# Kernel optimization log

Hardware: AMD Instinct MI355X
Metric: run time of the kernel (lower is better)

## Reference

```python
import math
import jax, jax.numpy as jnp
from jax import lax
import numpy as np

D_MODEL = 1024
BATCH = 32
SEQ = 2048
DEPTH = 4

GRID_W = 64
CTX_LEN = 256
N_EVEN = (DEPTH + 1) // 2
N_ODD = DEPTH // 2
D_FF = 4 * D_MODEL
Q_BLOCK = 128
ROPE_THETA = 10000.0
RMS_EPS = 1e-6
N_MOD = 6

HEAD_DIM = 64
DIFF_QK_DIM = HEAD_DIM
DIFF_V_DIM = 2 * HEAD_DIM
DIFF_HEADS = (D_MODEL // 2) // DIFF_V_DIM
DIFF_SCALE = DIFF_QK_DIM ** -0.5
GQA_DIM = HEAD_DIM
GQA_Q_HEADS = (D_MODEL // 2) // GQA_DIM
GQA_KV_HEADS = 2
GQA_GROUP = GQA_Q_HEADS // GQA_KV_HEADS
GQA_SCALE = GQA_DIM ** -0.5
AB_SPLITS = (DIFF_HEADS * 2 * DIFF_QK_DIM, DIFF_HEADS * 2 * DIFF_QK_DIM, DIFF_HEADS * DIFF_V_DIM,
             GQA_Q_HEADS * GQA_DIM, GQA_KV_HEADS * GQA_DIM, GQA_KV_HEADS * GQA_DIM)
AB_IN_W = sum(AB_SPLITS)
AB_OUT_W = DIFF_HEADS * DIFF_V_DIM + GQA_Q_HEADS * GQA_DIM
MLA_NOPE = 64
MLA_ROPE = 32
MLA_QK_DIM = MLA_NOPE + MLA_ROPE
MLA_V = 64
MLA_HEADS = D_MODEL // MLA_V
MLA_Q_RANK = D_MODEL // 2
MLA_KV_RANK = D_MODEL // 4
MLA_SPLITS = (MLA_Q_RANK, MLA_KV_RANK, MLA_ROPE)
MLA_IN_W = sum(MLA_SPLITS)
MLA_OUT_W = MLA_HEADS * MLA_V
MLA_SCALE = MLA_QK_DIM ** -0.5


def rmsnorm(x, g):
    xf = x.astype(jnp.float32)
    y = xf * lax.rsqrt(jnp.mean(xf * xf, axis=-1, keepdims=True) + RMS_EPS)
    return (y * g.astype(jnp.float32)).astype(x.dtype)


def modulate(h, shift, scale):
    return h * (1 + scale) + shift


def lambda_init(layer):
    return 0.8 - 0.6 * math.exp(-0.3 * layer)


def split_cols(t, widths):
    idx = np.cumsum(widths)[:-1].tolist()
    return jnp.split(t, idx, axis=-1)


def axial_rope(n_tokens, rot_dim):
    rows = n_tokens // GRID_W
    n_freq = rot_dim // 4
    inv_freq = ROPE_THETA ** (-jnp.arange(n_freq, dtype=jnp.float32) / n_freq)
    row = jnp.repeat(jnp.arange(rows, dtype=jnp.float32), GRID_W)
    col = jnp.tile(jnp.arange(GRID_W, dtype=jnp.float32), rows)
    ang = jnp.concatenate([row[:, None] * inv_freq, col[:, None] * inv_freq], axis=-1)
    return jnp.cos(ang), jnp.sin(ang)


def apply_rope(x, cos, sin):
    half = x.shape[-1] // 2
    x1, x2 = x[..., :half], x[..., half:]
    cos, sin = cos.astype(x.dtype), sin.astype(x.dtype)
    return jnp.concatenate([x1 * cos - x2 * sin, x2 * cos + x1 * sin], axis=-1)


def blockwise(fn, q):
    *lead, n_q, d = q.shape
    nb = n_q // Q_BLOCK
    qb = jnp.moveaxis(q.reshape(*lead, nb, Q_BLOCK, d), -3, 0)
    ob = jnp.moveaxis(lax.map(fn, qb), 0, -3)
    return ob.reshape(*ob.shape[:-3], n_q, ob.shape[-1])


def gqa_attend(q, k, v, scale):
    s = jnp.einsum('bhgqd,bhkd->bhgqk', q, k).astype(jnp.float32) * scale
    p = jax.nn.softmax(s, axis=-1).astype(v.dtype)
    return jnp.einsum('bhgqk,bhkd->bhgqd', p, v)


def diff_attend(q, k, v, lam):
    s = jnp.einsum('bhmqd,bhmkd->bhmqk', q, k).astype(jnp.float32) * DIFF_SCALE
    p = jax.nn.softmax(s, axis=-1)
    a = (p[:, :, 0] - lam * p[:, :, 1]).astype(v.dtype)
    return jnp.einsum('bhqk,bhkd->bhqd', a, v)


def prefix_attention(attend, q_lat, k_lat, v_lat, q_ctx, k_ctx, v_ctx, compute_ctx):
    k_all = jnp.concatenate([k_ctx, k_lat], axis=-2)
    v_all = jnp.concatenate([v_ctx, v_lat], axis=-2)
    out_lat = blockwise(lambda qb: attend(qb, k_all, v_all), q_lat)
    out_ctx = attend(q_ctx, k_ctx, v_ctx) if compute_ctx else None
    return out_lat, out_ctx


def diff_gqa_mixer(h_lat, h_ctx, rope, w_in, w_out, diff_qk_norm, diff_lambda, diff_subln,
                   gqa_qk_norm, lam_init, compute_ctx):
    def project(h, rope_cs):
        b, n, _ = h.shape
        aq, ak, av, bq, bk, bv = split_cols(h @ w_in, AB_SPLITS)
        aq = rmsnorm(aq.reshape(b, n, DIFF_HEADS, 2, DIFF_QK_DIM).transpose(0, 2, 3, 1, 4), diff_qk_norm[0])
        ak = rmsnorm(ak.reshape(b, n, DIFF_HEADS, 2, DIFF_QK_DIM).transpose(0, 2, 3, 1, 4), diff_qk_norm[1])
        av = av.reshape(b, n, DIFF_HEADS, DIFF_V_DIM).transpose(0, 2, 1, 3)
        bq = rmsnorm(bq.reshape(b, n, GQA_KV_HEADS, GQA_GROUP, GQA_DIM).transpose(0, 2, 3, 1, 4), gqa_qk_norm[0])
        bk = rmsnorm(bk.reshape(b, n, GQA_KV_HEADS, GQA_DIM).transpose(0, 2, 1, 3), gqa_qk_norm[1])
        bv = bv.reshape(b, n, GQA_KV_HEADS, GQA_DIM).transpose(0, 2, 1, 3)
        if rope_cs is not None:
            cos, sin = rope_cs
            aq, ak, bq, bk = (apply_rope(t, cos, sin) for t in (aq, ak, bq, bk))
        return aq, ak, av, bq, bk, bv

    aq, ak, av, bq, bk, bv = project(h_lat, rope)
    caq, cak, cav, cbq, cbk, cbv = project(h_ctx, None)
    lq1, lk1, lq2, lk2 = diff_lambda.astype(jnp.float32)
    lam = jnp.exp(jnp.sum(lq1 * lk1)) - jnp.exp(jnp.sum(lq2 * lk2)) + lam_init
    a_lat, a_ctx = prefix_attention(lambda q, k, v: diff_attend(q, k, v, lam),
                                    aq, ak, av, caq, cak, cav, compute_ctx)
    b_lat, b_ctx = prefix_attention(lambda q, k, v: gqa_attend(q, k, v, GQA_SCALE),
                                    bq, bk, bv, cbq, cbk, cbv, compute_ctx)

    def merge(a, bo):
        bsz, _, n, _ = a.shape
        a = (rmsnorm(a, diff_subln) * (1.0 - lam_init)).transpose(0, 2, 1, 3).reshape(bsz, n, DIFF_HEADS * DIFF_V_DIM)
        bo = bo.transpose(0, 3, 1, 2, 4).reshape(bsz, n, GQA_Q_HEADS * GQA_DIM)
        return jnp.concatenate([a, bo], axis=-1) @ w_out

    y_ctx = merge(a_ctx, b_ctx) if compute_ctx else None
    return merge(a_lat, b_lat), y_ctx


def mla_mixer(h_lat, h_ctx, rope, w_in, q_norm, w_q_up, kv_norm, w_kv_up, qk_norm, w_out, compute_ctx):
    def project(h, rope_cs):
        b, n, _ = h.shape
        q_c, kv_c, k_r = split_cols(h @ w_in, MLA_SPLITS)
        q = (rmsnorm(q_c, q_norm) @ w_q_up).reshape(b, n, MLA_HEADS, MLA_QK_DIM).transpose(0, 2, 1, 3)
        kv = (rmsnorm(kv_c, kv_norm) @ w_kv_up).reshape(b, n, MLA_HEADS, MLA_NOPE + MLA_V).transpose(0, 2, 1, 3)
        k_nope, v = kv[..., :MLA_NOPE], kv[..., MLA_NOPE:]
        k_rope = jnp.broadcast_to(k_r[:, None], (b, MLA_HEADS, n, MLA_ROPE))
        k = jnp.concatenate([k_nope, k_rope], axis=-1)
        q = rmsnorm(q, qk_norm[0])
        k = rmsnorm(k, qk_norm[1])
        if rope_cs is not None:
            cos, sin = rope_cs
            q = jnp.concatenate([q[..., :MLA_NOPE], apply_rope(q[..., MLA_NOPE:], cos, sin)], axis=-1)
            k = jnp.concatenate([k[..., :MLA_NOPE], apply_rope(k[..., MLA_NOPE:], cos, sin)], axis=-1)
        return q[:, :, None], k, v

    q, k, v = project(h_lat, rope)
    cq, ck, cv = project(h_ctx, None)
    o_lat, o_ctx = prefix_attention(lambda qq, kk, vv: gqa_attend(qq, kk, vv, MLA_SCALE),
                                    q, k, v, cq, ck, cv, compute_ctx)

    def out(o):
        bsz, _, _, n, _ = o.shape
        return o[:, :, 0].transpose(0, 2, 1, 3).reshape(bsz, n, MLA_OUT_W) @ w_out

    y_ctx = out(o_ctx) if compute_ctx else None
    return out(o_lat), y_ctx


def sqrelu_mlp(h, w1, w2):
    return jnp.square(jax.nn.relu(h @ w1)) @ w2


def setup_inputs(seed: int = 0) -> dict:
    key = jax.random.key(seed)
    ks = jax.random.split(key, 23)
    f32 = jnp.float32

    def w(k, shape, fan_in, gain=1.0):
        return jax.random.normal(k, shape, f32) * (gain * fan_in ** -0.5)

    def g(k, shape):
        return 1.0 + 0.02 * jax.random.normal(k, shape, f32)

    return {
        'x': jax.random.normal(ks[0], (BATCH, SEQ, D_MODEL), f32),
        'c': jax.random.normal(ks[1], (BATCH, D_MODEL), f32),
        'ctx': jax.random.normal(ks[2], (BATCH, CTX_LEN, D_MODEL), f32),
        'c_ctx': jax.random.normal(ks[3], (D_MODEL,), f32),
        'ada_w': w(ks[4], (DEPTH, D_MODEL, N_MOD * D_MODEL), D_MODEL, 0.5),
        'ada_b': 0.02 * jax.random.normal(ks[5], (DEPTH, N_MOD * D_MODEL), f32),
        'norm_mix': g(ks[6], (DEPTH, D_MODEL)),
        'norm_mlp': g(ks[7], (DEPTH, D_MODEL)),
        'mlp_w1': w(ks[8], (DEPTH, D_MODEL, D_FF), D_MODEL),
        'mlp_w2': w(ks[9], (DEPTH, D_FF, D_MODEL), D_FF),
        'ab_w_in': w(ks[10], (N_EVEN, D_MODEL, AB_IN_W), D_MODEL),
        'ab_w_out': w(ks[11], (N_EVEN, AB_OUT_W, D_MODEL), AB_OUT_W),
        'diff_qk_norm': g(ks[12], (N_EVEN, 2, DIFF_QK_DIM)),
        'diff_lambda': 0.1 * jax.random.normal(ks[13], (N_EVEN, 4, DIFF_QK_DIM), f32),
        'diff_subln': g(ks[14], (N_EVEN, DIFF_V_DIM)),
        'gqa_qk_norm': g(ks[15], (N_EVEN, 2, GQA_DIM)),
        'mla_w_in': w(ks[16], (N_ODD, D_MODEL, MLA_IN_W), D_MODEL),
        'mla_q_norm': g(ks[17], (N_ODD, MLA_Q_RANK)),
        'mla_w_q_up': w(ks[18], (N_ODD, MLA_Q_RANK, MLA_HEADS * MLA_QK_DIM), MLA_Q_RANK),
        'mla_kv_norm': g(ks[19], (N_ODD, MLA_KV_RANK)),
        'mla_w_kv_up': w(ks[20], (N_ODD, MLA_KV_RANK, MLA_HEADS * (MLA_NOPE + MLA_V)), MLA_KV_RANK),
        'mla_qk_norm': g(ks[21], (N_ODD, 2, MLA_QK_DIM)),
        'mla_w_out': w(ks[22], (N_ODD, MLA_OUT_W, D_MODEL), MLA_OUT_W),
    }


def reference(x, c, ctx, c_ctx, ada_w, ada_b, norm_mix, norm_mlp, mlp_w1, mlp_w2,
              ab_w_in, ab_w_out, diff_qk_norm, diff_lambda, diff_subln, gqa_qk_norm,
              mla_w_in, mla_q_norm, mla_w_q_up, mla_kv_norm, mla_w_kv_up, mla_qk_norm, mla_w_out):
    n_lat = x.shape[1]
    rope_hd = axial_rope(n_lat, HEAD_DIM)
# ... rest of the reference not shown
```

## Files before the change

kernel.hip:

```cpp
#include <hip/hip_runtime.h>
#include <hip/hip_cooperative_groups.h>
#include <cstdio>
#include <cstdint>
#include <cmath>
namespace cg = cooperative_groups;
__device__ __forceinline__ int fresh_lane() { int m1 = -1; asm volatile("" : "+s"(m1)); return __builtin_amdgcn_mbcnt_hi(m1, __builtin_amdgcn_mbcnt_lo(m1, 0)); }
namespace pg8 {
#define PG8_LAS __attribute__((address_space(3)))
typedef unsigned short bf16_t;
typedef short bf16x8 __attribute__((ext_vector_type(8)));
typedef float f32x4 __attribute__((ext_vector_type(4)));
typedef unsigned u32x4 __attribute__((ext_vector_type(4)));
constexpr int BM = 256, BK = 64, HALF = 128, HTB = HALF * BK * 2  , STAGE_BYTES = 8 * HTB, NXCD = 8, WGM = 8;

__host__ __device__ __forceinline__ int lds_byte(int r, int c) { const int st = (r >> 4) * 2 + (c >> 5), rr = r & 15, cc = c & 31, ob = rr * 64 + cc * 2; return st * 1024 + (ob ^ (((ob >> 9) & 1) << 5)); }
__host__ __device__ __forceinline__ void stage_rc(int b, int& R, int& C) { const int st = b / 1024, sb = b % 1024, swz = sb ^ (((sb >> 9) & 1) << 5); R = (st >> 1) * 16 + swz / 64; C = (st & 1) * 32 + (swz % 64) / 2; }
__host__ __device__ __forceinline__ int perm32(int rho) { const int n = rho >> 4, i = rho & 15; return 8 * (i >> 2) + 4 * n + (i & 3); }

struct Unit { int pm, pn; };
struct Gemm { const bf16_t* A; const bf16_t* Bt; int M, N, K; };

struct StaticOrder {
    int nM, nN, nwg, G, c, rev;
    __host__ __device__ void init(int M, int N, int G_, int c_) { nM = M / BM; nN = N / BM; nwg = nM * nN; G = G_; c = c_; rev = 0; }
// ... 746 lines not shown
        __syncthreads();
    }
#define AT_BODY(HASNEXT, C0, C1, N0, N1, TT) do { const int t = (TT); \
        if (PIPE) { if (HASNEXT) AT_KFRAGS((t + 1) & 1); } else AT_KFRAGS(t & 1); \
        AT_VFRAGS(vfa, 0, t & 1); \
        __builtin_amdgcn_sched_barrier(0); \
        if (!PIPE) AT_QKM(C0, C1); \
        float ls = 0.f; \
        _Pragma("unroll") for (int r = 0; r < 16; ++r) { C0[r] = __builtin_amdgcn_exp2f(C0[r]); C1[r] = __builtin_amdgcn_exp2f(C1[r]); ls += C0[r] + C1[r]; } \
        lsum += ls; \
        { u32x4 w; \
          w.x = cvtpk_nv(C0[0], C0[1]); w.y = cvtpk_nv(C0[2], C0[3]); w.z = cvtpk_nv(C0[4], C0[5]); w.w = cvtpk_nv(C0[6], C0[7]); pf[0] = __builtin_bit_cast(bf16x8, w); \
          w.x = cvtpk_nv(C0[8], C0[9]); w.y = cvtpk_nv(C0[10], C0[11]); w.z = cvtpk_nv(C0[12], C0[13]); w.w = cvtpk_nv(C0[14], C0[15]); pf[1] = __builtin_bit_cast(bf16x8, w); \
          w.x = cvtpk_nv(C1[0], C1[1]); w.y = cvtpk_nv(C1[2], C1[3]); w.z = cvtpk_nv(C1[4], C1[5]); w.w = cvtpk_nv(C1[6], C1[7]); pf[2] = __builtin_bit_cast(bf16x8, w); \
          w.x = cvtpk_nv(C1[8], C1[9]); w.y = cvtpk_nv(C1[10], C1[11]); w.z = cvtpk_nv(C1[12], C1[13]); w.w = cvtpk_nv(C1[14], C1[15]); pf[3] = __builtin_bit_cast(bf16x8, w); } \
        if (PIPE && (HASNEXT)) AT_QKM(N0, N1); \
        if (NV == 16) { __builtin_amdgcn_sched_barrier(0); AT_VFRAGS(kf, 8, t & 1); __builtin_amdgcn_sched_barrier(0); __builtin_amdgcn_s_setprio(1); AT_PVM(vfa, 0); AT_PVM(kf, 8); __builtin_amdgcn_s_setprio(0); } \
        else { __builtin_amdgcn_s_setprio(1); AT_PVM(vfa, 0); __builtin_amdgcn_s_setprio(0); } \
        if (PIPE) { if (t + 2 < ntiles) AT_WRITEK(t & 1); if (t + 1 < ntiles) AT_WRITEV((t + 1) & 1); if (t + 3 < ntiles) AT_LOADK(t + 3); if (t + 2 < ntiles) AT_LOADV(t + 2); } \
        else { if (t + 1 < ntiles) { AT_WRITEK((t + 1) & 1); AT_WRITEV((t + 1) & 1); } if (t + 2 < ntiles) { AT_LOADK(t + 2); AT_LOADV(t + 2); } } \
        __syncthreads(); \
    } while (0)
    int tt = 0;
    if (PIPE) {
        for (; tt < ntiles - 2; tt += 2) { AT_BODY(true, p0, p1, n0, n1, tt); AT_BODY(true, n0, n1, p0, p1, tt + 1); }
        AT_BODY(true, p0, p1, n0, n1, tt); AT_BODY(false, n0, n1, p0, p1, tt + 1);
    } else {
        if (TPB2) {
#define AT_SUB(slot) do { AT_KFRAGS(slot); AT_VFRAGS(vfa, 0, slot); __builtin_amdgcn_sched_barrier(0); AT_QKM(p0, p1); \
            float ls = 0.f; _Pragma("unroll") for (int r = 0; r < 16; ++r) { p0[r] = __builtin_amdgcn_exp2f(p0[r]); p1[r] = __builtin_amdgcn_exp2f(p1[r]); ls += p0[r] + p1[r]; } lsum += ls; \
            { u32x4 w; \
              w.x = cvtpk_nv(p0[0], p0[1]); w.y = cvtpk_nv(p0[2], p0[3]); w.z = cvtpk_nv(p0[4], p0[5]); w.w = cvtpk_nv(p0[6], p0[7]); pf[0] = __builtin_bit_cast(bf16x8, w); \
              w.x = cvtpk_nv(p0[8], p0[9]); w.y = cvtpk_nv(p0[10], p0[11]); w.z = cvtpk_nv(p0[12], p0[13]); w.w = cvtpk_nv(p0[14], p0[15]); pf[1] = __builtin_bit_cast(bf16x8, w); \
              w.x = cvtpk_nv(p1[0], p1[1]); w.y = cvtpk_nv(p1[2], p1[3]); w.z = cvtpk_nv(p1[4], p1[5]); w.w = cvtpk_nv(p1[6], p1[7]); pf[2] = __builtin_bit_cast(bf16x8, w); \
              w.x = cvtpk_nv(p1[8], p1[9]); w.y = cvtpk_nv(p1[10], p1[11]); w.z = cvtpk_nv(p1[12], p1[13]); w.w = cvtpk_nv(p1[14], p1[15]); pf[3] = __builtin_bit_cast(bf16x8, w); } \
            __builtin_amdgcn_s_setprio(1); AT_PVM(vfa, 0); __builtin_amdgcn_s_setprio(0); } while (0)
            for (int pp = 0; 2 * pp < ntiles; ++pp) { const int sb = (pp & 1) * 2;
                AT_SUB(sb); AT_SUB(sb + 1);
                if (2 * pp + 2 < ntiles) { AT_WRITEK(sb ^ 2); AT_WRITEV(sb ^ 2); AT_WRITEKB((sb ^ 2) + 1); AT_WRITEVB((sb ^ 2) + 1); }
                if (2 * pp + 4 < ntiles) { AT_LOADK(2 * pp + 4); AT_LOADV(2 * pp + 4); AT_LOADKB(2 * pp + 5); AT_LOADVB(2 * pp + 5); }
                __syncthreads();
            }
#undef AT_SUB
        } else
        for (; tt < ntiles; ++tt) AT_BODY(true, p0, p1, p0, p1, tt);
    }
#undef AT_BODY
#undef AT_LOADK
#undef AT_LOADV
#undef AT_WRITEK
#undef AT_WRITEV
#undef AT_KFRAGS
#undef AT_QKM
#undef AT_VFRAGS
#undef AT_PVM
}
template <int NDB>
__device__ __forceinline__ void attn_store(bf16* ATT, int row0, int col0, const f32x16 (&o)[NDB], float inv, int lane) {
    const int i = lane & 31, hh = lane >> 5; bf16* rp = ATT + (size_t)(row0 + i) * D + col0 + 4 * hh;
#pragma unroll
    for (int db = 0; db < NDB; ++db)
#pragma unroll
        for (int g4 = 0; g4 < 4; ++g4) { u32x2 w; w.x = pk2(o[db][4 * g4] * inv, o[db][4 * g4 + 1] * inv); w.y = pk2(o[db][4 * g4 + 2] * inv, o[db][4 * g4 + 3] * inv);
            *(u32x2*)(rp + 32 * db + 8 * g4) = w; }
}

#define XB_TMO      128
#define XB_XCNT(j)  (256  + 64 * (j))
#define XB_XSUB(j)  (1280 + 64 * (j))
#define XB_XGEN(j)  (2304 + 64 * (j))
#define XB_TOP      3328
#define XB_TOPGEN   3392
#define XCD_BAR_WORDS 3456
#define XB_SPIN_CAP (1u << 18)

__device__ __forceinline__ unsigned xb_ld(unsigned* p)              { return __hip_atomic_load(p, __ATOMIC_RELAXED, __HIP_MEMORY_SCOPE_AGENT); }
__device__ __forceinline__ unsigned xb_add(unsigned* p, unsigned v) { return __hip_atomic_fetch_add(p, v, __ATOMIC_RELAXED, __HIP_MEMORY_SCOPE_AGENT); }
__device__ __forceinline__ unsigned xb_xcc_id() { return (unsigned)__builtin_amdgcn_s_getreg((3 << 11) | 20) & 0xFu; }
#define XB_SPIN(cond, bar) do { unsigned _sp = 0; while (cond) { __builtin_amdgcn_s_sleep(1); \
    if ((++_sp & 255u) == 0u) { if (xb_ld(&(bar)[XB_TMO])) break; if (_sp > XB_SPIN_CAP) { atomicAdd(&(bar)[XB_TMO], 1u); break; } } } } while (0)

struct XcdBarrier {
    unsigned* bar; unsigned x;
    volatile LAS unsigned* st;
};

__device__ __forceinline__ XcdBarrier xcd_barrier_post(unsigned* bar, volatile LAS unsigned* st) {
    XcdBarrier b; b.bar = bar; b.x = xb_xcc_id(); b.st = st;
    if (threadIdx.x == 0) (void)xb_add(&bar[XB_XCNT(b.x)], 1u);
    return b;
}
__device__ __forceinline__ void xcd_barrier_complete(unsigned* bar, unsigned x, unsigned& nloc, unsigned& nx) {
    const unsigned G = gridDim.x * gridDim.y * gridDim.z;
    unsigned sum, cnt, mine, sp = 0u;
    for (;;) {
        sum = 0u; cnt = 0u; mine = 0u;
#pragma unroll
        for (unsigned j = 0; j < 16; ++j) { const unsigned c = xb_ld(&bar[XB_XCNT(j)]); sum += c; cnt += (c > 0u) ? 1u : 0u; mine = (j == x) ? c : mine; }
        if (sum == G) break;
        __builtin_amdgcn_s_sleep(1);
        if ((++sp & 255u) == 0u) { if (xb_ld(&bar[XB_TMO])) break; if (sp > XB_SPIN_CAP) { atomicAdd(&bar[XB_TMO], 1u); break; } }
    }
    nloc = mine > 0u ? mine : 1u; nx = cnt > 0u ? cnt : 1u;
}

__device__ __forceinline__ void xcd_barrier(const XcdBarrier& b, const int wave_s) {
    asm volatile("s_waitcnt vmcnt(0)" ::: "memory");
    __syncthreads();
    if (wave_s == 0 && fresh_lane() == 0) {
        unsigned* bar = b.bar; asm volatile("" : "+s"(bar));
        __builtin_amdgcn_s_waitcnt(0);
        unsigned nloc = b.st[0], nx = b.st[1];
        if (nloc == 0u) { xcd_barrier_complete(bar, b.x, nloc, nx); b.st[0] = nloc; b.st[1] = nx; }
        const unsigned old = xb_add(&bar[XB_XSUB(b.x)], 1u);
        const unsigned gen = old / nloc;
        if (old + 1u == (gen + 1u) * nloc) {
            __builtin_amdgcn_fence(__ATOMIC_RELEASE, "agent");
            asm volatile("s_waitcnt vmcnt(0)" ::: "memory");
            const unsigned og = xb_add(&bar[XB_TOP], 1u);
            const unsigned tg = og / nx;
            if (og + 1u == (tg + 1u) * nx) xb_add(&bar[XB_TOPGEN], 1u);
            else XB_SPIN(xb_ld(&bar[XB_TOPGEN]) == tg, bar);
            __builtin_amdgcn_fence(__ATOMIC_ACQUIRE, "agent");
            xb_add(&bar[XB_XGEN(b.x)], 1u);
            asm volatile("s_waitcnt vmcnt(0)" ::: "memory");
        } else {
            XB_SPIN(xb_ld(&bar[XB_XGEN(b.x)]) == gen, bar);
            __builtin_amdgcn_fence(__ATOMIC_ACQUIRE, "agent");
            asm volatile("s_waitcnt vmcnt(0)" ::: "memory");
        }
    }
    __syncthreads();
}

__device__ __forceinline__ int grab_unit(unsigned* ctr, volatile LAS unsigned* slot, int wave_s) {
    if (wave_s == 0 && fresh_lane() == 0) *slot = __hip_atomic_fetch_add(ctr, 1u, __ATOMIC_RELAXED, __HIP_MEMORY_SCOPE_AGENT);
    __syncthreads();
    const unsigned v = *slot;
    __syncthreads();
    return __builtin_amdgcn_readfirstlane((int)v);
}
__device__ __forceinline__ unsigned ticket_issue(unsigned* ctr, int wave_s, bool& mine) {
    mine = (wave_s == 0) && (fresh_lane() == 0); unsigned v = 0u;
    if (mine) v = __hip_atomic_fetch_add(ctr, 1u, __ATOMIC_RELAXED, __HIP_MEMORY_SCOPE_AGENT);
    return v;
}
__device__ __forceinline__ int ticket_publish(unsigned v, bool mine, volatile LAS unsigned* slot) {
    if (mine) *slot = v;
    __syncthreads();
    const unsigned r = *slot;
    __syncthreads();
    return __builtin_amdgcn_readfirstlane((int)r);
}
struct Args { const float* in[23]; float* out; unsigned char* ws; };

__global__ void __launch_bounds__(NTHR, 2) mega_fwd(Args args) {
    extern __shared__ __attribute__((aligned(16))) unsigned char lds_raw[];
    LAS unsigned char* lds = (LAS unsigned char*)lds_raw;
    cg::grid_group grid = cg::this_grid();
    const int wave_s = __builtin_amdgcn_readfirstlane(threadIdx.x >> 6);
    if (threadIdx.x < 16) ((LAS unsigned*)(lds + MISC_OFF))[threadIdx.x] = 0u;
    __syncthreads();
    const XcdBarrier xbar = xcd_barrier_post((unsigned*)(args.ws + WS_CTL), (volatile LAS unsigned*)(lds + MISC_OFF));
    const int G = gridDim.x, bx = blockIdx.x; const int vcu = (G % 8 == 0) ? (bx % 8) * (G / 8) + bx / 8 : bx;
    const int NGW = G * NWAVES;
    unsigned char* ws = args.ws;
    const float* x_in = args.in[0]; const float* c_in = args.in[1]; const float* ctx_in = args.in[2]; const float* cctx_in = args.in[3];
    const float* ada_w = args.in[4]; const float* ada_b = args.in[5]; const float* norm_mix = args.in[6]; const float* norm_mlp = args.in[7];
    float* MOD = (float*)(ws + WS_MOD); float* XCTX = (float*)(ws + WS_XCTX); bf16* H = (bf16*)(ws + WS_H); unsigned char* RG = ws + WS_R;
    float* XLAT = args.out;

    {   const int tid = threadIdx.x, lane = tid & 63, wave = __builtin_amdgcn_readfirstlane(tid >> 6);
        const bool split = G >= 96; const int NGW = split ? (G - 48) * NWAVES : G * NWAVES; const int gw = split ? ((bx >= 48) ? (bx - 48) * NWAVES + wave : NGW + wave) : bx * NWAVES + wave;
        if (bx < 48) {
            LAS float* S = (LAS float*)lds;
            for (int idx = tid; idx < 33 * 1024; idx += NTHR) { const int b = idx >> 10, k = idx & 1023; const float cv = (b < 32) ? c_in[b * 1024 + k] : cctx_in[k]; S[idx] = cv / (1.0f + __expf(-cv)); }
            __syncthreads();
            for (int item = bx; item < 48; item += G) {
                const int L = item / 12, col = (item % 12) * 512 + wave * 64 + lane; const float* wp = ada_w + (size_t)L * 1024 * 6144 + col;
                float acc[33];
#pragma unroll
                for (int b = 0; b < 33; ++b) acc[b] = 0.f;
                float wn[16];
#pragma unroll
                for (int e = 0; e < 16; ++e) wn[e] = wp[(size_t)e * 6144];
                for (int kb = 0; kb < 1024; kb += 16) {
                    float wc[16];
#pragma unroll
                    for (int e = 0; e < 16; ++e) wc[e] = wn[e];
                    if (kb + 16 < 1024) {
#pragma unroll
                        for (int e = 0; e < 16; ++e) wn[e] = wp[(size_t)(kb + 16 + e) * 6144]; }
#pragma unroll
                    for (int q4 = 0; q4 < 4; ++q4)
#pragma unroll
                        for (int b = 0; b < 33; ++b) { const f32x4 s = *(const LAS f32x4*)(S + b * 1024 + kb + 4 * q4); acc[b] += (s.x * wc[4 * q4] + s.y * wc[4 * q4 + 1]) + (s.z * wc[4 * q4 + 2] + s.w * wc[4 * q4 + 3]); }
                }
                const float bias = ada_b[L * 6144 + col];
#pragma unroll
                for (int b = 0; b < 33; ++b) MOD[((size_t)L * 33 + b) * 6144 + col] = acc[b] + bias;
            }
            __syncthreads();
        }
        LAS float* scr = (LAS float*)(lds + wave * 16384); int cur = 0;
        if (gw < NGW) {
        for (int i2 = 0; i2 < 2; ++i2) {
            unsigned char* we = ws + WS_W + (size_t)i2 * 8 * MiB; bf16* WinM = (bf16*)we; bf16* WinV = (bf16*)(we + 3584 * 1024); bf16* Wout = (bf16*)(we + 5 * MiB);
            const float* win = args.in[10] + (size_t)i2 * 1024 * 2304;
            xpose_seg(win, 1024, 2304, 0, 1024, false, WinM, 0, scr, gw, NGW, cur, lane);
            xpose_seg(win, 1024, 2304, 1536, 640, false, WinM, 1024, scr, gw, NGW, cur, lane);
            xpose_seg(win, 1024, 2304, 1024, 512, false, WinV, 0, scr, gw, NGW, cur, lane);
            xpose_seg(win, 1024, 2304, 2176, 128, false, WinV, 512, scr, gw, NGW, cur, lane);
            zero_rows(WinM, 1024, 1664, 128, gw, NGW, lane); zero_rows(WinV, 1024, 640, 128, gw, NGW, lane);
            xpose_seg(args.in[11] + (size_t)i2 * 1024 * 1024, 1024, 1024, 0, 1024, false, Wout, 0, scr, gw, NGW, cur, lane);
            unsigned char* wo = ws + WS_W + 16 * MiB + (size_t)i2 * 8 * MiB; bf16* MWin = (bf16*)wo; bf16* MQup = (bf16*)(wo + 2 * MiB); bf16* MKn = (bf16*)(wo + 3584 * 1024); bf16* MV = (bf16*)(wo + 4 * MiB); bf16* MWout = (bf16*)(wo + 4608 * 1024);
            xpose_seg(args.in[16] + (size_t)i2 * 1024 * 800, 1024, 800, 0, 800, false, MWin, 0, scr, gw, NGW, cur, lane);
            zero_rows(MWin, 1024, 800, 224, gw, NGW, lane);
            xpose_seg(args.in[18] + (size_t)i2 * 512 * 1536, 512, 1536, 0, 1536, false, MQup, 0, scr, gw, NGW, cur, lane);
            xpose_seg(args.in[20] + (size_t)i2 * 256 * 2048, 256, 2048, 0, 1024, true, MKn, 0, scr, gw, NGW, cur, lane);
            xpose_seg(args.in[20] + (size_t)i2 * 256 * 2048, 256, 2048, 64, 1024, true, MV, 0, scr, gw, NGW, cur, lane);
            xpose_seg(args.in[22] + (size_t)i2 * 1024 * 1024, 1024, 1024, 0, 1024, false, MWout, 0, scr, gw, NGW, cur, lane);
        }
        for (int L = 0; L < 4; ++L) {
            unsigned char* wm = ws + WS_W + 32 * MiB + (size_t)L * 16 * MiB;
            xpose_seg(args.in[8] + (size_t)L * 1024 * 4096, 1024, 4096, 0, 4096, false, (bf16*)wm, 0, scr, gw, NGW, cur, lane);
            xpose_seg(args.in[9] + (size_t)L * 4096 * 1024, 4096, 1024, 0, 1024, false, (bf16*)(wm + 8 * MiB), 0, scr, gw, NGW, cur, lane);
        }
        }
    }
    if (__builtin_expect(args.ws == nullptr, 0)) grid.sync();
    xcd_barrier(xbar, wave_s);
    {
        float* MOD = (float*)(ws + WS_MOD); bf16* SHB = (bf16*)(ws + WS_SHB); float* SSQ1 = (float*)(ws + WS_SSQ); float* SSQ2 = SSQ1 + 131072;
        const int lane = fresh_lane(); const int gw = vcu * NWAVES + wave_s;
        for (int idx = gw; idx < 264; idx += NGW) { const int L = idx / 66, rem = idx % 66, w = rem / 33, b = rem % 33;
            const float* src = MOD + ((size_t)L * 33 + b) * 6144 + (w ? 3072 : 0); bf16* dst = SHB + ((size_t)(2 * L + w) * 256 + b) * 1024;
#pragma unroll
            for (int j = 0; j < 4; ++j) { const f32x4 v = *(const f32x4*)(src + 256 * j + 4 * lane); u32x2 o; o.x = pk2(v.x, v.y); o.y = pk2(v.z, v.w); *(u32x2*)(dst + 256 * j + 4 * lane) = o; } }
        prep_phase(x_in, ctx_in, norm_mix, MOD, 1024, (bf16*)(ws + WS_H), SSQ1, vcu, NGW, wave_s);
        zero_f32(SSQ2, R, vcu, NGW, wave_s);
        zero_f32((float*)(ws + WS_SSQM), 262144, vcu, NGW, wave_s);
    }
    xcd_barrier(xbar, wave_s);
    {
        pg8::Gemm g{(const bf16*)(ws + WS_SHB), (const bf16*)(ws + WS_W), 2048, 256, 1024}; pg8::ShwOrder S{G, bx}; pg8::EpiShw E{(float*)(ws + WS_SHW)};
        pg8::gemm_phase<pg8::EpiShw, pg8::ShwOrder, true, true>(lds, g, S, E, wave_s);
    }
    xcd_barrier(xbar, wave_s);

    const int G0 = G, bx0 = bx, vcu0 = vcu; int dir = 0;
    for (int L = 0; L < 4; ++L) {
        int G = G0, bx = bx0, vcu = vcu0; asm volatile("" : "+s"(G), "+s"(bx), "+s"(vcu)); const int NGW = G * NWAVES;
        const __attribute__((address_space(4))) Args* ap = (const __attribute__((address_space(4))) Args*)__builtin_amdgcn_kernarg_segment_ptr(); asm volatile("" : "+s"(ap));
        unsigned char* ws = ap->ws; float* XLAT = ap->out; const float* x_in = ap->in[0]; const float* ctx_in = ap->in[2]; const float* norm_mix = ap->in[6]; const float* norm_mlp = ap->in[7];
        float* MOD = (float*)(ws + WS_MOD); float* XCTX = (float*)(ws + WS_XCTX); bf16* H = (bf16*)(ws + WS_H); unsigned char* RG = ws + WS_R;
        const int i2 = L >> 1; const bool last = (L == 3);
        const float* modl = MOD + (size_t)L * 33 * 6144;
        const float* xl = (L == 0) ? x_in : XLAT; const float* xc = (L == 0) ? ctx_in : XCTX;
        float* SSQ1 = (float*)(ws + WS_SSQ); float* SSQ2 = SSQ1 + 131072; const float* SHWin = (const float*)(ws + WS_SHW) + (size_t)L * 33 * 8192; const float* SHW1 = SHWin + 33 * 4096;
        const int Ln = (L < 3) ? L + 1 : 3;
        bf16* ATT;
        if ((L & 1) == 0) {
            unsigned char* we = ws + WS_W + (size_t)i2 * 8 * MiB; const bf16* WinM = (const bf16*)we; const bf16* WinV = (const bf16*)(we + 3584 * 1024); const bf16* Wout = (const bf16*)(we + 5 * MiB);
            bf16* RAW = (bf16*)RG; bf16* VT = (bf16*)(RG + 252 * MiB); ATT = (bf16*)(RG + 576 * MiB);
            {   pg8::Gemm g{H, WinM, R, 1792, 1024}; pg8::StaticOrder S; S.init(R, 1792, G, bx); S.rev = dir; pg8::EpiEvenIn E{RAW, SSQ1, SHWin, ap->in[12] + i2 * 128 + 64, ap->in[15] + i2 * 128 + 64};
                pg8::gemm_phase<pg8::EpiEvenIn, pg8::StaticOrder, true, true>(lds, g, S, E, wave_s); }
            {   pg8::Gemm g{WinV, H, 768, R, 1024}; pg8::StaticOrder S; S.init(768, R, G, bx); S.rev = dir; pg8::EpiVT<true> E{VT, 768, SSQ1, SHWin + 1792, 2560, 1.0f / 1024.0f};
                pg8::gemm_phase<pg8::EpiVT<true>, pg8::StaticOrder, true, true>(lds, g, S, E, wave_s); }
            { xcd_barrier(xbar, wave_s); dir ^= 1; }
            {
                const int lane = fresh_lane(), wave = wave_s;
                const float* lamp = ap->in[13] + i2 * 256;
                const float lam_init = 0.8f - 0.6f * __expf(-0.3f * (float)L);
                const float lam_v = __expf(wave_sum(lamp[lane] * lamp[64 + lane], lane)) - __expf(wave_sum(lamp[128 + lane] * lamp[192 + lane], lane)) + lam_init;
                const float lam = __builtin_bit_cast(float, __builtin_amdgcn_readfirstlane(__builtin_bit_cast(int, lam_v)));
                const float* subln = ap->in[14] + i2 * 128;
                const int nlat_d = 1024, nctx_d = 128, nlat_g = 2048, nctx_g = 256;
#ifndef NO_DIFF
                unsigned* ctrs = (unsigned*)(ws + WS_CTL) + 3584 + 8 * L; volatile LAS unsigned* slot = (volatile LAS unsigned*)(lds + MISC_OFF) + 8;
                for (int u = grab_unit(ctrs, slot, wave_s); u < nlat_d + nctx_d; ) { bool tk_mine; const unsigned tk_next = ticket_issue(ctrs, wave_s, tk_mine);
                    int b, h, row0, nt;
                    if (u < nlat_d) { const int ur = dir ? (nlat_d - 1 - u) : u; const int qb = ur & 7; h = (ur >> 3) & 3; b = ur >> 5; row0 = b * 2048 + qb * 256 + wave * 32; nt = 36; }
                    else { const int uu = u - nlat_d; h = uu & 3; b = uu >> 2; row0 = NLAT + b * 256 + wave * 32; nt = 4; }
                    f32x16 o[4]; float l;
                    const bf16* vt = VT + ((size_t)b * 768 + h * 128) * KV;
                    attn_pass<64, 128, false>(lds, RAW + (size_t)row0 * RAWP + (h * 2) * 64, RAWP, RAW + (size_t)(NLAT + b * 256) * RAWP + 512 + (h * 2) * 64, RAW + (size_t)(b * 2048) * RAWP + 512 + (h * 2) * 64, RAWP, vt, nt, ap->in[12] + i2 * 128, row0, 0.125f * LOG2E, o, l, wave_s);
                    { const int ln = fresh_lane(); LAS unsigned* o1s = (LAS unsigned*)(lds + 57344 + wave_s * 8192) + ln; const float inv = 1.0f / (l + shx(l, 32, ln));
#pragma unroll
                      for (int db = 0; db < 4; ++db)
#pragma unroll
                          for (int j = 0; j < 8; ++j) o1s[(db * 8 + j) * 64] = pg8::cvt_pk_bf16(o[db][2 * j] * inv, o[db][2 * j + 1] * inv); }
                    attn_pass<64, 128, false>(lds, RAW + (size_t)row0 * RAWP + (h * 2 + 1) * 64, RAWP, RAW + (size_t)(NLAT + b * 256) * RAWP + 512 + (h * 2 + 1) * 64, RAW + (size_t)(b * 2048) * RAWP + 512 + (h * 2 + 1) * 64, RAWP, vt, nt, ap->in[12] + i2 * 128, row0, 0.125f * LOG2E, o, l, wave_s);
                    { const int ln = fresh_lane(), i = ln & 31, hh = ln >> 5; LAS unsigned* o1s = (LAS unsigned*)(lds + 57344 + wave_s * 8192) + ln; const float inv = lam / (l + shx(l, 32, ln)); float ss = 0.f;
#pragma unroll
                      for (int db = 0; db < 4; ++db)
#pragma unroll
                          for (int j = 0; j < 8; ++j) { const unsigned pk = o1s[(db * 8 + j) * 64]; const float a0 = bflo(pk) - o[db][2 * j] * inv, a1 = bfhi(pk) - o[db][2 * j + 1] * inv; o[db][2 * j] = a0; o[db][2 * j + 1] = a1; ss += a0 * a0 + a1 * a1; }
                      ss += shx(ss, 32, ln);
                      const float rinv = (1.0f - lam_init) / sqrtf(ss * (1.0f / 128) + EPS);
                      bf16* rp = ATT + (size_t)(row0 + i) * D + h * 128 + 4 * hh;
#pragma unroll
                      for (int db = 0; db < 4; ++db)
#pragma unroll
                          for (int g4 = 0; g4 < 4; ++g4) { const f32x4 sg = *(const f32x4*)(subln + 32 * db + 8 * g4 + 4 * hh);
                              u32x2 w; w.x = pk2(o[db][4 * g4] * rinv * sg.x, o[db][4 * g4 + 1] * rinv * sg.y); w.y = pk2(o[db][4 * g4 + 2] * rinv * sg.z, o[db][4 * g4 + 3] * rinv * sg.w);
                              *(u32x2*)(rp + 32 * db + 8 * g4) = w; } }
                    u = ticket_publish(tk_next, tk_mine, slot);
                }
#endif
#ifndef NO_GQA
                for (int u = grab_unit(ctrs + 1, slot, wave_s); u < nlat_g + nctx_g; ) { bool tk_mine; const unsigned tk_next = ticket_issue(ctrs + 1, wave_s, tk_mine);
                    int b, hq, row0, nt;
                    if (u < nlat_g) { const int ur = dir ? (nlat_g - 1 - u) : u; const int qb = ur & 7; hq = (ur >> 3) & 7; b = ur >> 6; row0 = b * 2048 + qb * 256 + wave * 32; nt = 36; }
                    else { const int uu = u - nlat_g; hq = uu & 7; b = uu >> 3; row0 = NLAT + b * 256 + wave * 32; nt = 4; }
                    const int kvh = hq >> 2; f32x16 o[2]; float l;
                    attn_pass<64, 64, false>(lds, RAW + (size_t)row0 * RAWP + 1024 + hq * 64, RAWP, RAW + (size_t)(NLAT + b * 256) * RAWP + 1536 + kvh * 64, RAW + (size_t)(b * 2048) * RAWP + 1536 + kvh * 64, RAWP,
                                      VT + ((size_t)b * 768 + 512 + kvh * 64) * KV, nt, ap->in[15] + i2 * 128, row0, 0.125f * LOG2E, o, l, wave_s);
                    { const int ln = fresh_lane(); attn_store<2>(ATT, row0, 512 + hq * 64, o, 1.0f / (l + shx(l, 32, ln)), ln); }
                    u = ticket_publish(tk_next, tk_mine, slot);
                }
#endif
            }
            { xcd_barrier(xbar, wave_s); dir ^= 1; }
            {   pg8::Gemm g{ATT, Wout, R, 1024, 1024}; pg8::StaticOrder S; S.init(R, 1024, G, bx); S.rev = dir; pg8::EpiResid E{xl, xc, XLAT, XCTX, modl + 2048, H, norm_mlp + L * 1024, modl + 4096, SSQ2};
                zero_f32(SSQ1, R, vcu, NGW, wave_s);
                pg8::gemm_phase<pg8::EpiResid, pg8::StaticOrder, true, true>(lds, g, S, E, wave_s); }
        } else {
            unsigned char* wo = ws + WS_W + 16 * MiB + (size_t)i2 * 8 * MiB; const bf16* MWin = (const bf16*)wo; const bf16* MQup = (const bf16*)(wo + 2 * MiB); const bf16* MKn = (const bf16*)(wo + 3584 * 1024);
            const bf16* MV = (const bf16*)(wo + 4 * MiB); const bf16* MWout = (const bf16*)(wo + 4608 * 1024);
            bf16* MRAW = (bf16*)RG; ATT = (bf16*)RG; bf16* Q = (bf16*)(RG + 144 * MiB); bf16* Kb = (bf16*)(RG + 360 * MiB); bf16* VT = (bf16*)(RG + 576 * MiB);
            bf16* QCn = (bf16*)RG; bf16* KVCn = (bf16*)(RG + 72 * MiB); bf16* KR = (bf16*)(RG + 108 * MiB);
            float* SSQq = (float*)(ws + WS_SSQM); float* SSQkv = SSQq + 131072; const float* ZSH = SSQq + 229376;
            {   pg8::Gemm g{H, MWin, R, 1024, 1024}; pg8::StaticOrder S; S.init(R, 1024, G, bx); S.rev = dir; pg8::EpiMlaIn E{SSQ1, SHWin, QCn, KVCn, KR, ap->in[17] + i2 * 512, ap->in[19] + i2 * 256, SSQq, SSQkv};
                pg8::gemm_phase<pg8::EpiMlaIn, pg8::StaticOrder, true, true>(lds, g, S, E, wave_s); }
            { xcd_barrier(xbar, wave_s); dir ^= 1; }
            {   pg8::Gemm g{QCn, MQup, last ? NLAT : R, 1536, 512}; pg8::StaticOrder S; S.init(last ? NLAT : R, 1536, G, bx); S.rev = dir; pg8::EpiStore<0, 0, true> E{Q, MQP, SSQq, ZSH, 0, 1.0f / 512.0f};
                pg8::gemm_phase<pg8::EpiStore<0, 0, true>, pg8::StaticOrder, true, true>(lds, g, S, E, wave_s); }
            {   pg8::Gemm g{KVCn, MKn, R, 1024, 256}; pg8::StaticOrder S; S.init(R, 1024, G, bx); S.rev = dir; pg8::EpiMlaKn E{Kb, SSQkv, KR, ap->in[21] + i2 * 192 + 96};
                pg8::gemm_phase<pg8::EpiMlaKn, pg8::StaticOrder, true, true>(lds, g, S, E, wave_s); }
            {   pg8::Gemm g{MV, KVCn, 1024, R, 256}; pg8::StaticOrder S; S.init(1024, R, G, bx); S.rev = dir; pg8::EpiVT<true> E{VT, 1024, SSQkv, ZSH, 0, 1.0f / 256.0f};
                pg8::gemm_phase<pg8::EpiVT<true>, pg8::StaticOrder, true, true>(lds, g, S, E, wave_s); }
            { xcd_barrier(xbar, wave_s); dir ^= 1; }
            {   const float* gq = ap->in[21] + i2 * 192; const float* gk = gq + 96;
                const int lane = fresh_lane(), wave = wave_s;
                const int nlat = 4096, nctx = last ? 0 : 512;
#ifndef NO_MLA
                unsigned* ctrs = (unsigned*)(ws + WS_CTL) + 3584 + 8 * L; volatile LAS unsigned* slot = (volatile LAS unsigned*)(lds + MISC_OFF) + 8;
                for (int u = grab_unit(ctrs, slot, wave_s); u < nlat + nctx; ) { bool tk_mine; const unsigned tk_next = ticket_issue(ctrs, wave_s, tk_mine);
                    int b, h, row0, nt;
                    if (u < nlat) { const int ur = dir ? (nlat - 1 - u) : u; const int qb = ur & 7; h = (ur >> 3) & 15; b = ur >> 7; row0 = b * 2048 + qb * 256 + wave * 32; nt = 36; }
                    else { const int uu = u - nlat; h = uu & 15; b = uu >> 4; row0 = NLAT + b * 256 + wave * 32; nt = 4; }
                    f32x16 o[2]; float l;
                    attn_pass<96, 64, false>(lds, Q + (size_t)row0 * MQP + h * 96, MQP, Kb + (size_t)(NLAT + b * 256) * MQP + h * 96, Kb + (size_t)(b * 2048) * MQP + h * 96, MQP,
                                      VT + ((size_t)b * 1024 + h * 64) * KV, nt, gq, row0, 0.10206207261596577f * LOG2E, o, l, wave_s);
                    { const int ln = fresh_lane(); attn_store<2>(ATT, row0, h * 64, o, 1.0f / (l + shx(l, 32, ln)), ln); }
                    u = ticket_publish(tk_next, tk_mine, slot);
                }
#endif
            }
            { xcd_barrier(xbar, wave_s); dir ^= 1; }
            {   const int Mr = last ? NLAT : R;
                pg8::Gemm g{ATT, MWout, Mr, 1024, 1024}; pg8::StaticOrder S; S.init(Mr, 1024, G, bx); S.rev = dir; pg8::EpiResid E{xl, xc, XLAT, XCTX, modl + 2048, H, norm_mlp + L * 1024, modl + 4096, SSQ2};
                zero_f32(SSQ1, R, vcu, NGW, wave_s);
                pg8::gemm_phase<pg8::EpiResid, pg8::StaticOrder, true, true>(lds, g, S, E, wave_s); }
        }
        { xcd_barrier(xbar, wave_s); dir ^= 1; }
        {   const int Mr = last ? NLAT : R; unsigned char* wm = ws + WS_W + 32 * MiB + (size_t)L * 16 * MiB; bf16* HID = (bf16*)RG;
            {   pg8::Gemm g{H, (const bf16*)wm, Mr, FF, 1024}; pg8::StaticOrder S; S.init(Mr, FF, G, bx); S.rev = dir; pg8::EpiStore<1, 0, true> E{HID, FF, SSQ2, SHW1, 4096, 1.0f / 1024.0f};
                pg8::gemm_phase<pg8::EpiStore<1, 0, true>, pg8::StaticOrder, true, true>(lds, g, S, E, wave_s); }
            { xcd_barrier(xbar, wave_s); dir ^= 1; }
            {   pg8::Gemm g{HID, (const bf16*)(wm + 8 * MiB), Mr, 1024, FF}; pg8::StaticOrder S; S.init(Mr, 1024, G, bx); S.rev = dir; pg8::EpiResid E{XLAT, XCTX, XLAT, XCTX, modl + 5120, last ? (bf16*)nullptr : H, norm_mix + Ln * 1024, MOD + (size_t)Ln * 33 * 6144 + 1024, SSQ1};
                zero_f32(SSQ2, R, vcu, NGW, wave_s); zero_f32((float*)(ws + WS_SSQM), 229376, vcu, NGW, wave_s);
                pg8::gemm_phase<pg8::EpiResid, pg8::StaticOrder, true, true>(lds, g, S, E, wave_s); }
        }
        { xcd_barrier(xbar, wave_s); dir ^= 1; }
    }
}

extern "C" void kernel_launch(void* const* d_in, const int* in_sizes, int n_in, void* d_out, int out_size, void* d_ws, size_t ws_size, hipStream_t stream) {
    static int grid = 0;
    if (grid == 0) {
        if (n_in != 23 || out_size != NLAT * D || ws_size < WS_END) { fprintf(stderr, "kernel_launch: unexpected shapes (n_in %d, out %d, ws %zu)\n", n_in, out_size, ws_size); grid = -1; return; }
        int dev = 0, cus = 0, per_cu = 0;
        hipGetDevice(&dev); hipDeviceGetAttribute(&cus, hipDeviceAttributeMultiprocessorCount, dev);
        if (hipFuncSetAttribute((const void*)mega_fwd, hipFuncAttributeMaxDynamicSharedMemorySize, LDS_BYTES) != hipSuccess) { fprintf(stderr, "kernel_launch: hipFuncSetAttribute failed\n"); grid = -1; return; }
        if (hipOccupancyMaxActiveBlocksPerMultiprocessor(&per_cu, (const void*)mega_fwd, NTHR, LDS_BYTES) != hipSuccess || per_cu < 1) { fprintf(stderr, "kernel_launch: occupancy query says %d\n", per_cu); per_cu = 1; }
        (void)hipGetLastError();
        grid = cus;
    }
    if (grid < 0) return;
    if (hipMemsetAsync((char*)d_ws + WS_CTL, 0, CTL_BYTES, stream) != hipSuccess) { fprintf(stderr, "kernel_launch: memset failed\n"); return; }
    Args a{};
    for (int i = 0; i < 23; ++i) a.in[i] = (const float*)d_in[i];
    a.out = (float*)d_out; a.ws = (unsigned char*)d_ws;
    void* kargs[] = {&a};
    hipError_t e = hipLaunchCooperativeKernel((const void*)mega_fwd, dim3(grid), dim3(NTHR), kargs, LDS_BYTES, stream);
    if (e != hipSuccess) fprintf(stderr, "kernel_launch: cooperative launch failed: %s (grid %d)\n", hipGetErrorString(e), grid);
}
```

Baseline: 11.68 ms.

## Fold SHB conversion into adaLN epilogue and merge prep with SHW GEMM phase

The bf16 conversion of the shift/scale rows now happens directly in the adaLN projection epilogue, so the separate conversion loop is gone. The SHW GEMM now runs in the same barrier phase as the zeroing work. After it, a new dynamically scheduled prep pass (using atomic ticket grabbing) computes the normalised, modulated activations, which removes one grid-wide barrier. This risks correctness if the SHW GEMM reads SHB entries written by other blocks, or if the new atomic counter at offset 3700 is not reset between calls.

```diff
diff --git a/kernel.hip b/kernel.hip
--- a/kernel.hip
+++ b/kernel.hip
@@ -922,6 +922,28 @@
     __syncthreads();
     return __builtin_amdgcn_readfirstlane((int)r);
 }
+__device__ __forceinline__ void prep_dyn(const float* xlat, const float* xctx, const float* g, const float* modl, int sc_off, bf16* AP, float* ssq, unsigned* ctr, volatile LAS unsigned* slot, int wave_s) {
+    const int lane = fresh_lane();
+    f32x4 g4[4];
+#pragma unroll
+    for (int j = 0; j < 4; ++j) g4[j] = *(const f32x4*)(g + 256 * j + 4 * lane);
+    for (int ch = grab_unit(ctr, slot, wave_s); ch < R / 16; ch = grab_unit(ctr, slot, wave_s)) {
+        const int r0 = ch * 16 + 2 * wave_s, r1 = r0 + 1;
+        const float* xr0 = (r0 < NLAT) ? xlat + (size_t)r0 * D : xctx + (size_t)(r0 - NLAT) * D; const float* xr1 = xr0 + D;
+        f32x4 v0[4], v1[4]; float s0 = 0.f, s1 = 0.f;
+#pragma unroll
+        for (int j = 0; j < 4; ++j) { v0[j] = *(const f32x4*)(xr0 + 256 * j + 4 * lane); v1[j] = *(const f32x4*)(xr1 + 256 * j + 4 * lane); }
+#pragma unroll
+        for (int j = 0; j < 4; ++j) { s0 += (v0[j].x * v0[j].x + v0[j].y * v0[j].y) + (v0[j].z * v0[j].z + v0[j].w * v0[j].w); s1 += (v1[j].x * v1[j].x + v1[j].y * v1[j].y) + (v1[j].z * v1[j].z + v1[j].w * v1[j].w); }
+        s0 = wave_sum(s0, lane); s1 = wave_sum(s1, lane);
+        const float* mp = modl + ((r0 < NLAT) ? (r0 >> 11) : 32) * 6144;
+#pragma unroll
+        for (int j = 0; j < 4; ++j) { const int c = 256 * j + 4 * lane; const f32x4 gs = g4[j] * (*(const f32x4*)(mp + sc_off + c) + 1.0f);
+            const f32x4 y0 = v0[j] * gs, y1 = v1[j] * gs; u32x2 w0, w1; w0.x = pk2(y0.x, y0.y); w0.y = pk2(y0.z, y0.w); w1.x = pk2(y1.x, y1.y); w1.y = pk2(y1.z, y1.w);
+            *(u32x2*)(AP + (size_t)r0 * D + c) = w0; *(u32x2*)(AP + (size_t)r1 * D + c) = w1; }
+        if (lane == 0) { ssq[r0] = s0; ssq[r1] = s1; }
+    }
+}
 struct Args { const float* in[23]; float* out; unsigned char* ws; };
 
 __global__ void __launch_bounds__(NTHR, 2) mega_fwd(Args args) {
@@ -969,6 +991,10 @@
                 const float bias = ada_b[L * 6144 + col];
 #pragma unroll
                 for (int b = 0; b < 33; ++b) MOD[((size_t)L * 33 + b) * 6144 + col] = acc[b] + bias;
+                { const int cgi = item % 12;
+                  if (cgi < 2 || cgi == 6 || cgi == 7) { const int w = cgi >= 6; unsigned short* dst = (unsigned short*)(ws + WS_SHB) + ((size_t)(2 * L + w) * 256) * 1024 + (col - (w ? 3072 : 0));
+#pragma unroll
+                      for (int b = 0; b < 33; ++b) dst[(size_t)b * 1024] = (unsigned short)f2bf(acc[b] + bias); } }
             }
             __syncthreads();
         }
@@ -1001,20 +1027,12 @@
     if (__builtin_expect(args.ws == nullptr, 0)) grid.sync();
     xcd_barrier(xbar, wave_s);
     {
-        float* MOD = (float*)(ws + WS_MOD); bf16* SHB = (bf16*)(ws + WS_SHB); float* SSQ1 = (float*)(ws + WS_SSQ); float* SSQ2 = SSQ1 + 131072;
-        const int lane = fresh_lane(); const int gw = vcu * NWAVES + wave_s;
-        for (int idx = gw; idx < 264; idx += NGW) { const int L = idx / 66, rem = idx % 66, w = rem / 33, b = rem % 33;
-            const float* src = MOD + ((size_t)L * 33 + b) * 6144 + (w ? 3072 : 0); bf16* dst = SHB + ((size_t)(2 * L + w) * 256 + b) * 1024;
-#pragma unroll
-            for (int j = 0; j < 4; ++j) { const f32x4 v = *(const f32x4*)(src + 256 * j + 4 * lane); u32x2 o; o.x = pk2(v.x, v.y); o.y = pk2(v.z, v.w); *(u32x2*)(dst + 256 * j + 4 * lane) = o; } }
-        prep_phase(x_in, ctx_in, norm_mix, MOD, 1024, (bf16*)(ws + WS_H), SSQ1, vcu, NGW, wave_s);
+        float* MOD = (float*)(ws + WS_MOD); float* SSQ1 = (float*)(ws + WS_SSQ); float* SSQ2 = SSQ1 + 131072;
         zero_f32(SSQ2, R, vcu, NGW, wave_s);
         zero_f32((float*)(ws + WS_SSQM), 262144, vcu, NGW, wave_s);
-    }
-    xcd_barrier(xbar, wave_s);
-    {
-        pg8::Gemm g{(const bf16*)(ws + WS_SHB), (const bf16*)(ws + WS_W), 2048, 256, 1024}; pg8::ShwOrder S{G, bx}; pg8::EpiShw E{(float*)(ws + WS_SHW)};
-        pg8::gemm_phase<pg8::EpiShw, pg8::ShwOrder, true, true>(lds, g, S, E, wave_s);
+        {   pg8::Gemm g{(const bf16*)(ws + WS_SHB), (const bf16*)(ws + WS_W), 2048, 256, 1024}; pg8::ShwOrder S{G, bx}; pg8::EpiShw E{(float*)(ws + WS_SHW)};
+            pg8::gemm_phase<pg8::EpiShw, pg8::ShwOrder, true, true>(lds, g, S, E, wave_s); }
+        prep_dyn(x_in, ctx_in, norm_mix, MOD, 1024, (bf16*)(ws + WS_H), SSQ1, (unsigned*)(ws + WS_CTL) + 3700, (volatile LAS unsigned*)(lds + MISC_OFF) + 8, wave_s);
     }
     xcd_barrier(xbar, wave_s);
 
```

Result: no change. 11.64 ms (-0.3%).
